# Optimization experiments

Hardware: AMD Instinct MI355X
Metric: run time of the kernel (lower is better)

## Reference

```python
"""Hybrid chunk-causal streaming-encoder block (1 layer) with parallel gated token mixers.

Inputs:
  x : (BATCH, SEQ, D_MODEL) float32 residual stream
  p : (DEPTH, BATCH, SEQ, 256) float32 per-layer input embeddings
  plus per-layer parameters stacked along a leading DEPTH axis and a final norm gain.
Output: (BATCH, SEQ, D_MODEL) float32.

Per layer:
  h = RMSNorm(x)
  one combined input projection h @ w_in -> [diff q | diff k | diff v | MLA c_q | MLA c_kv | MLA k_rope | gate A | gate B]
  branch A: differential attention (partial rotary on first quarter of head dims, theta 5e5)
  branch B: multi-head latent attention (low-rank q and kv, decoupled shared rotary key)
  each branch projected to D_MODEL, merged by per-channel sigmoid gates, one output projection, residual add
  SwiGLU FFN (pre-RMSNorm), residual add
  per-layer embedding: (p[i] @ w_ple) * sigmoid(RMSNorm(x) @ w_ple_gate + b), residual add
Final RMSNorm.
All attention is chunk-causal: key chunk index <= query chunk index (CHUNK = 64).
"""
import math
import jax, jax.numpy as jnp
from jax import lax
import numpy as np

D_MODEL = 1024
BATCH = 16
SEQ = 2048
DEPTH = 1

CHUNK = 64
Q_BLOCK = 128
NORM_EPS = 1e-6
NEG_INF = -1e30

DIFF_HEAD_DIM = 64
DIFF_HEADS = D_MODEL // (2 * DIFF_HEAD_DIM)
DIFF_V_DIM = 2 * DIFF_HEAD_DIM
DIFF_ROT_DIM = DIFF_HEAD_DIM // 4
ROPE_THETA = 500000.0

MLA_HEADS = 8
MLA_NOPE_DIM = 64
MLA_ROPE_DIM = 32
MLA_V_DIM = 64
MLA_Q_LORA = 3 * D_MODEL // 8
MLA_KV_LORA = D_MODEL // 4
MLA_ROPE_THETA = 10000.0

FFN_HIDDEN = ((8 * D_MODEL + 3 * 256 - 1) // (3 * 256)) * 256

PLE_DIM = 256

IN_SPLITS = (
    2 * DIFF_HEADS * DIFF_HEAD_DIM,
    2 * DIFF_HEADS * DIFF_HEAD_DIM,
    DIFF_HEADS * DIFF_V_DIM,
    MLA_Q_LORA,
    MLA_KV_LORA,
    MLA_ROPE_DIM,
    D_MODEL,
    D_MODEL,
)
IN_COLS = sum(IN_SPLITS)
IN_SPLIT_POINTS = [int(c) for c in np.cumsum(IN_SPLITS)[:-1]]


def rmsnorm(x, g):
    xf = x.astype(jnp.float32)
    y = xf * lax.rsqrt(jnp.mean(xf * xf, axis=-1, keepdims=True) + NORM_EPS)
    return (y * g.astype(jnp.float32)).astype(x.dtype)


def apply_rope(x, rot_dim, theta):
    """Rotary (rotate-half) on the first rot_dim channels of x: (B, S, H, d)."""
    seq = x.shape[1]
    half = rot_dim // 2
    pos = jnp.arange(seq, dtype=jnp.float32)
    inv_freq = theta ** (-(jnp.arange(0, rot_dim, 2, dtype=jnp.float32) / rot_dim))
    ang = pos[:, None] * inv_freq[None, :]
    cos = jnp.cos(ang)[None, :, None, :]
    sin = jnp.sin(ang)[None, :, None, :]
    xr = x[..., :rot_dim].astype(jnp.float32)
    x1, x2 = xr[..., :half], xr[..., half:]
    rot = jnp.concatenate([x1 * cos - x2 * sin, x2 * cos + x1 * sin], axis=-1).astype(x.dtype)
    return jnp.concatenate([rot, x[..., rot_dim:]], axis=-1)


def chunk_mask(q_start, seq):
    """(Q_BLOCK, seq) boolean: key chunk <= query chunk."""
    q_chunk = (q_start + jnp.arange(Q_BLOCK)) // CHUNK
    k_chunk = jnp.arange(seq) // CHUNK
    return k_chunk[None, :] <= q_chunk[:, None]


def masked_softmax(scores, mask):
    s = jnp.where(mask, scores.astype(jnp.float32), NEG_INF)
    return jax.nn.softmax(s, axis=-1)


def blocks_to_seq(o):
    """(NB, B, H, Q_BLOCK, d) -> (B, S, H, d)."""
    nb, b, h, qb, d = o.shape
    return jnp.transpose(o, (1, 0, 3, 2, 4)).reshape(b, nb * qb, h, d)


def diff_attention(q1, q2, k1, k2, v, lam):
    """q*, k*: (B, H, S, d); v: (B, H, S, 2d); lam: scalar. Returns (B, S, H, 2d)."""
    seq = q1.shape[2]
    scale = DIFF_HEAD_DIM ** -0.5

    def block(i):
        s0 = i * Q_BLOCK
        mask = chunk_mask(s0, seq)
        qb1 = lax.dynamic_slice_in_dim(q1, s0, Q_BLOCK, axis=2)
        qb2 = lax.dynamic_slice_in_dim(q2, s0, Q_BLOCK, axis=2)
        a1 = masked_softmax(jnp.einsum('bhqd,bhkd->bhqk', qb1, k1).astype(jnp.float32) * scale, mask)
        a2 = masked_softmax(jnp.einsum('bhqd,bhkd->bhqk', qb2, k2).astype(jnp.float32) * scale, mask)
        w = (a1 - lam * a2).astype(v.dtype)
        return jnp.einsum('bhqk,bhkd->bhqd', w, v)

    return blocks_to_seq(lax.map(block, jnp.arange(seq // Q_BLOCK)))


def mla_attention(q_nope, q_rope, k_nope, k_rope, v):
    """q_nope,k_nope: (B,H,S,dn); q_rope: (B,H,S,dr); k_rope: (B,S,dr) shared; v: (B,H,S,dv)."""
    seq = q_nope.shape[2]
    scale = (MLA_NOPE_DIM + MLA_ROPE_DIM) ** -0.5

    def block(i):
        s0 = i * Q_BLOCK
        mask = chunk_mask(s0, seq)
        qn = lax.dynamic_slice_in_dim(q_nope, s0, Q_BLOCK, axis=2)
        qr = lax.dynamic_slice_in_dim(q_rope, s0, Q_BLOCK, axis=2)
        s = (jnp.einsum('bhqd,bhkd->bhqk', qn, k_nope).astype(jnp.float32)
             + jnp.einsum('bhqr,bkr->bhqk', qr, k_rope).astype(jnp.float32)) * scale
        a = masked_softmax(s, mask).astype(v.dtype)
        return jnp.einsum('bhqk,bhkd->bhqd', a, v)

    return blocks_to_seq(lax.map(block, jnp.arange(seq // Q_BLOCK)))


def setup_inputs(seed: int = 0) -> dict:
    key = jax.random.key(seed)
    ks = jax.random.split(key, 32)
    f32 = jnp.float32

    def nrm(k, shape, scale):
        return jax.random.normal(k, shape, f32) * scale

    def gain(k, shape):
        return 1.0 + 0.05 * jax.random.normal(k, shape, f32)

    L, D = DEPTH, D_MODEL
    return {
        "x": nrm(ks[0], (BATCH, SEQ, D), 1.0),
        "p": nrm(ks[1], (DEPTH, BATCH, SEQ, PLE_DIM), 1.0),
        "attn_norm": gain(ks[2], (L, D)),
        "w_in": nrm(ks[3], (L, D, IN_COLS), D ** -0.5),
        "b_gate": nrm(ks[4], (L, 2, D), 0.1),
        "lam_q1": nrm(ks[5], (L, DIFF_HEAD_DIM), 0.1),
        "lam_k1": nrm(ks[6], (L, DIFF_HEAD_DIM), 0.1),
        "lam_q2": nrm(ks[7], (L, DIFF_HEAD_DIM), 0.1),
        "lam_k2": nrm(ks[8], (L, DIFF_HEAD_DIM), 0.1),
        "diff_subln": gain(ks[9], (L, DIFF_V_DIM)),
        "w_o_diff": nrm(ks[10], (L, DIFF_HEADS * DIFF_V_DIM, D), (DIFF_HEADS * DIFF_V_DIM) ** -0.5),
        "q_norm": gain(ks[11], (L, MLA_Q_LORA)),
        "w_uq": nrm(ks[12], (L, MLA_Q_LORA, MLA_HEADS * (MLA_NOPE_DIM + MLA_ROPE_DIM)), MLA_Q_LORA ** -0.5),
        "kv_norm": gain(ks[13], (L, MLA_KV_LORA)),
        "w_ukv": nrm(ks[14], (L, MLA_KV_LORA, MLA_HEADS * (MLA_NOPE_DIM + MLA_V_DIM)), MLA_KV_LORA ** -0.5),
        "w_o_mla": nrm(ks[15], (L, MLA_HEADS * MLA_V_DIM, D), (MLA_HEADS * MLA_V_DIM) ** -0.5),
        "w_out": nrm(ks[16], (L, D, D), D ** -0.5),
        "ffn_norm": gain(ks[17], (L, D)),
        "w_ffn_gate": nrm(ks[18], (L, D, FFN_HIDDEN), D ** -0.5),
        "w_ffn_up": nrm(ks[19], (L, D, FFN_HIDDEN), D ** -0.5),
        "w_ffn_down": nrm(ks[20], (L, FFN_HIDDEN, D), FFN_HIDDEN ** -0.5),
        "ple_norm": gain(ks[21], (L, D)),
        "w_ple_gate": nrm(ks[22], (L, D, D), D ** -0.5),
        "b_ple_gate": nrm(ks[23], (L, D), 0.1),
        "w_ple": nrm(ks[24], (L, PLE_DIM, D), PLE_DIM ** -0.5),
        "final_norm": gain(ks[25], (D,)),
    }


def reference(x, p, attn_norm, w_in, b_gate, lam_q1, lam_k1, lam_q2, lam_k2, diff_subln,
              w_o_diff, q_norm, w_uq, kv_norm, w_ukv, w_o_mla, w_out, ffn_norm,
              w_ffn_gate, w_ffn_up, w_ffn_down, ple_norm, w_ple_gate, b_ple_gate, w_ple,
              final_norm):
    B, S, _ = x.shape
    for i in range(DEPTH):
        h = rmsnorm(x, attn_norm[i])
        proj = jnp.einsum('bsd,dc->bsc', h, w_in[i])
        dq, dk, dv, cq, ckv, kr, ga, gb = jnp.split(proj, IN_SPLIT_POINTS, axis=-1)

        dq = apply_rope(dq.reshape(B, S, 2 * DIFF_HEADS, DIFF_HEAD_DIM), DIFF_ROT_DIM, ROPE_THETA)
        dk = apply_rope(dk.reshape(B, S, 2 * DIFF_HEADS, DIFF_HEAD_DIM), DIFF_ROT_DIM, ROPE_THETA)
        dq = jnp.transpose(dq.reshape(B, S, DIFF_HEADS, 2, DIFF_HEAD_DIM), (3, 0, 2, 1, 4))
        dk = jnp.transpose(dk.reshape(B, S, DIFF_HEADS, 2, DIFF_HEAD_DIM), (3, 0, 2, 1, 4))
        dv = jnp.transpose(dv.reshape(B, S, DIFF_HEADS, DIFF_V_DIM), (0, 2, 1, 3))
        lam_init = 0.8 - 0.6 * math.exp(-0.3 * i)
        lam = (jnp.exp(jnp.sum(lam_q1[i].astype(jnp.float32) * lam_k1[i].astype(jnp.float32)))
               - jnp.exp(jnp.sum(lam_q2[i].astype(jnp.float32) * lam_k2[i].astype(jnp.float32)))
               + lam_init)
        od = diff_attention(dq[0], dq[1], dk[0], dk[1], dv, lam)
        od = rmsnorm(od, diff_subln[i]) * (1.0 - lam_init)
        out_a = jnp.einsum('bsc,cd->bsd', od.reshape(B, S, DIFF_HEADS * DIFF_V_DIM), w_o_diff[i])

        q = jnp.einsum('bsr,rc->bsc', rmsnorm(cq, q_norm[i]), w_uq[i])
        q = q.reshape(B, S, MLA_HEADS, MLA_NOPE_DIM + MLA_ROPE_DIM)
        q_nope = jnp.transpose(q[..., :MLA_NOPE_DIM], (0, 2, 1, 3))
        q_rope = jnp.transpose(apply_rope(q[..., MLA_NOPE_DIM:], MLA_ROPE_DIM, MLA_ROPE_THETA), (0, 2, 1, 3))
        kv = jnp.einsum('bsr,rc->bsc', rmsnorm(ckv, kv_norm[i]), w_ukv[i])
        kv = kv.reshape(B, S, MLA_HEADS, MLA_NOPE_DIM + MLA_V_DIM)
        k_nope = jnp.transpose(kv[..., :MLA_NOPE_DIM], (0, 2, 1, 3))
        v_mla = jnp.transpose(kv[..., MLA_NOPE_DIM:], (0, 2, 1, 3))
        k_rope = apply_rope(kr[:, :, None, :], MLA_ROPE_DIM, MLA_ROPE_THETA)[:, :, 0, :]
        om = mla_attention(q_nope, q_rope, k_nope, k_rope, v_mla)
        out_b = jnp.einsum('bsc,cd->bsd', om.reshape(B, S, MLA_HEADS * MLA_V_DIM), w_o_mla[i])

        merged = jax.nn.sigmoid(ga + b_gate[i, 0]) * out_a + jax.nn.sigmoid(gb + b_gate[i, 1]) * out_b
        x = x + jnp.einsum('bsd,de->bse', merged, w_out[i])

        h = rmsnorm(x, ffn_norm[i])
        hid = jax.nn.silu(jnp.einsum('bsd,df->bsf', h, w_ffn_gate[i])) * jnp.einsum('bsd,df->bsf', h, w_ffn_up[i])
        x = x + jnp.einsum('bsf,fd->bsd', hid, w_ffn_down[i])

        h = rmsnorm(x, ple_norm[i])
        gate = jax.nn.sigmoid(jnp.einsum('bsd,de->bse', h, w_ple_gate[i]) + b_ple_gate[i])
        x = x + jnp.einsum('bsp,pd->bsd', p[i], w_ple[i]) * gate

    return rmsnorm(x, final_norm)
```

## Files before the change

### kernel.hip

```cpp
#include <hip/hip_runtime.h>
#include <hip/hip_cooperative_groups.h>
#include <cstdio>
#include <cstdint>
namespace cg = cooperative_groups;

constexpr int M_TOK = 32768, SEQ_LEN = 2048;
constexpr float NEPS = 1e-6f;
constexpr float LOG2E_F = 1.4426950408889634f;
constexpr float QS_D = 0.125f * LOG2E_F;
constexpr float QS_M = 0.10206207261596575f * LOG2E_F;
namespace pg8 {
#define PG8_LAS __attribute__((address_space(3)))
typedef unsigned short bf16_t;
typedef short bf16x8 __attribute__((ext_vector_type(8)));
typedef float f32x4 __attribute__((ext_vector_type(4)));
typedef unsigned u32x4 __attribute__((ext_vector_type(4)));
constexpr int BM = 256, BK = 64, HALF = 128, HTB = HALF * BK * 2  , STAGE_BYTES = 8 * HTB, NXCD = 8, WGM = 8;

__host__ __device__ __forceinline__ int lds_byte(int r, int c) { const int st = (r >> 4) * 2 + (c >> 5), rr = r & 15, cc = c & 31, ob = rr * 64 + cc * 2; return st * 1024 + (ob ^ (((ob >> 9) & 1) << 5)); }
__host__ __device__ __forceinline__ void stage_rc(int b, int& R, int& C) { const int st = b / 1024, sb = b % 1024, swz = sb ^ (((sb >> 9) & 1) << 5); R = (st >> 1) * 16 + swz / 64; C = (st & 1) * 32 + (swz % 64) / 2; }
__host__ __device__ __forceinline__ int perm32(int rho) { const int n = rho >> 4, i = rho & 15; return 8 * (i >> 2) + 4 * n + (i & 3); }

struct Unit { int pm, pn; };
struct Gemm { const bf16_t* A; const bf16_t* Bt; int M, N, K; };

struct StaticOrder {
    int nM, nN, nwg, G, c;
    __host__ __device__ void init(int M, int N, int G_, int c_) { nM = M / BM; nN = N / BM; nwg = nM * nN; G = G_; c = c_; }
    __host__ __device__ bool next(int i, Unit& u) const {
        const long L = (long)i * G + c; if (L >= nwg) return false;
        int wgid = (int)L; { const int q = nwg / NXCD, r = nwg % NXCD, xcd = wgid % NXCD, off = wgid / NXCD; wgid = (xcd < r ? xcd * (q + 1) : r * (q + 1) + (xcd - r) * q) + off; }
        const int nig = WGM * nN, gid = wgid / nig, fm = gid * WGM, gsz = (nM - fm) < WGM ? (nM - fm) : WGM;
        u.pm = fm + ((wgid % nig) % gsz); u.pn = (wgid % nig) / gsz; return true;
    }
    __device__ __forceinline__ void a_ready(const Unit&) const {}
    __device__ __forceinline__ void done(const Unit&) const {}
};

typedef unsigned u32x4 __attribute__((ext_vector_type(4)));
typedef unsigned u32x2 __attribute__((ext_vector_type(2)));
typedef float f32x2 __attribute__((ext_vector_type(2)));
typedef __bf16 bf16x2_t __attribute__((ext_vector_type(2)));
__device__ __forceinline__ unsigned pk2(float lo, float hi) { f32x2 v = {lo, hi}; bf16x2_t b = __builtin_convertvector(v, bf16x2_t); return __builtin_bit_cast(unsigned, b); }
__device__ __forceinline__ void st8(bf16_t* p, f32x4 a, f32x4 b) { u32x4 w; w.x = pk2(a[0], a[1]); w.y = pk2(a[2], a[3]); w.z = pk2(b[0], b[1]); w.w = pk2(b[2], b[3]); *(u32x4*)p = w; }
__device__ __forceinline__ void ld8(const bf16_t* p, f32x4& a, f32x4& b) { const u32x4 w = *(const u32x4*)p;
    a[0] = __uint_as_float(w.x << 16); a[1] = __uint_as_float(w.x & 0xffff0000u); a[2] = __uint_as_float(w.y << 16); a[3] = __uint_as_float(w.y & 0xffff0000u);
    b[0] = __uint_as_float(w.z << 16); b[1] = __uint_as_float(w.z & 0xffff0000u); b[2] = __uint_as_float(w.w << 16); b[3] = __uint_as_float(w.w & 0xffff0000u); }
__device__ __forceinline__ float sigm(float x) { return __builtin_amdgcn_rcpf(1.f + __expf(-x)); }
__device__ __forceinline__ f32x4 sigm4(f32x4 x) { f32x4 o; o[0] = sigm(x[0]); o[1] = sigm(x[1]); o[2] = sigm(x[2]); o[3] = sigm(x[3]); return o; }
__device__ __forceinline__ float quad_sum(float s) { s += __shfl_xor(s, 16); s += __shfl_xor(s, 32); return s; }
__device__ __forceinline__ float sq4(f32x4 v) { return (v[0] * v[0] + v[1] * v[1]) + (v[2] * v[2] + v[3] * v[3]); }
__device__ __forceinline__ f32x4 rope4(f32x4 v, f32x4 t) { f32x4 o; o[0] = v[0] * t[0] - v[1] * t[1]; o[1] = v[1] * t[0] + v[0] * t[1]; o[2] = v[2] * t[2] - v[3] * t[3]; o[3] = v[3] * t[2] + v[2] * t[3]; return o; }
#define EPI_FENCE() asm volatile("" ::: "memory")
#define EPI_LOOP_AM _Pragma("unroll") for (int ai = 0; ai < 2; ++ai) _Pragma("unroll") for (int m = 0; m < 4; ++m)

struct EpiInProj {
    static constexpr bool PERM = true, AFTER_DRAIN = false;
    bf16_t *QD, *KD, *VD, *SA, *SB, *CKV, *CQ, *KR; float *SSQ, *SSKV; const float* bgate; const float* tabD; const float* tabM;
    __device__ __forceinline__ void operator()(const f32x4 (&acc)[2][2][4][2], const Unit& u, int wr, int wc, int fr, int fq) const {
        const int pn = u.pn, rbase = u.pm * BM + wr * 64 + fr, lc = wc * 32 + fq * 8;
        if (pn < 8) {
            bf16_t* dst = (pn < 4 ? QD : KD) + (pn & 3) * 256 + lc; const float sc = pn < 4 ? QS_D : 1.f;
            const bool rp = ((wc & 1) == 0) && (fq < 2);
            EPI_LOOP_AM { const int row = rbase + ai * HALF + m * 16; f32x4 t0 = {1.f, 0.f, 1.f, 0.f}, t1 = t0;
                if (rp) { const f32x4* tp = (const f32x4*)(tabD + ((size_t)(row & (SEQ_LEN - 1)) * 8 + 4 * fq) * 2); t0 = tp[0]; t1 = tp[1]; }
#pragma unroll
                for (int bj = 0; bj < 2; ++bj) st8(dst + (size_t)row * 1024 + bj * HALF, rope4(acc[ai][bj][m][0], t0) * sc, rope4(acc[ai][bj][m][1], t1) * sc);
                EPI_FENCE(); }
        } else if (pn < 12) {
            bf16_t* dst = VD + (pn - 8) * 256 + lc;
// ... 43 lines not shown
                const f32x4* tp = (const f32x4*)(tb + (rp ? hl - 64 : 0)); const f32x4 t0 = rp ? tp[0] : id, t1 = rp ? tp[1] : id;
                st8(QM + (size_t)row * 768 + c0 + bj * HALF, rope4(acc[ai][bj][m][0] * rstd, t0), rope4(acc[ai][bj][m][1] * rstd, t1)); EPI_FENCE(); }
            }
    }
};
struct EpiKVUp {
    static constexpr bool PERM = true, AFTER_DRAIN = false;
    const float* SSKV; bf16_t* KVM;
    __device__ __forceinline__ void operator()(const f32x4 (&acc)[2][2][4][2], const Unit& u, int wr, int wc, int fr, int fq) const {
        const int rbase = u.pm * BM + wr * 64 + fr, c0 = u.pn * BM + wc * 32 + fq * 8;
        EPI_LOOP_AM { const int row = rbase + ai * HALF + m * 16;
            const f32x4 s0 = *(const f32x4*)(SSKV + (size_t)row * 4);
            const float rstd = __builtin_amdgcn_rsqf(((s0[0] + s0[1]) + (s0[2] + s0[3])) * (1.f / 256.f) + NEPS);
#pragma unroll
            for (int bj = 0; bj < 2; ++bj) st8(KVM + (size_t)row * 1024 + c0 + bj * HALF, acc[ai][bj][m][0] * rstd, acc[ai][bj][m][1] * rstd);
            EPI_FENCE(); }
    }
};
struct EpiOutA {
    static constexpr bool PERM = true, AFTER_DRAIN = false;
    const bf16_t* SA; bf16_t* T;
    __device__ __forceinline__ void operator()(const f32x4 (&acc)[2][2][4][2], const Unit& u, int wr, int wc, int fr, int fq) const {
        const int rbase = u.pm * BM + wr * 64 + fr, c0 = u.pn * BM + wc * 32 + fq * 8;
        EPI_LOOP_AM { const int row = rbase + ai * HALF + m * 16;
#pragma unroll
            for (int bj = 0; bj < 2; ++bj) { const size_t o = (size_t)row * 1024 + c0 + bj * HALF; f32x4 g0, g1; ld8(SA + o, g0, g1);
                st8(T + o, acc[ai][bj][m][0] * g0, acc[ai][bj][m][1] * g1); }
            EPI_FENCE(); }
    }
};
struct EpiOutB {
    static constexpr bool PERM = true, AFTER_DRAIN = false;
    const bf16_t* SB; const bf16_t* T; bf16_t* MG;
    __device__ __forceinline__ void operator()(const f32x4 (&acc)[2][2][4][2], const Unit& u, int wr, int wc, int fr, int fq) const {
        const int rbase = u.pm * BM + wr * 64 + fr, c0 = u.pn * BM + wc * 32 + fq * 8;
        EPI_LOOP_AM { const int row = rbase + ai * HALF + m * 16;
#pragma unroll
            for (int bj = 0; bj < 2; ++bj) { const size_t o = (size_t)row * 1024 + c0 + bj * HALF; f32x4 g0, g1; ld8(SB + o, g0, g1);
                f32x4 t0, t1; ld8(T + o, t0, t1);
                st8(MG + o, t0 + acc[ai][bj][m][0] * g0, t1 + acc[ai][bj][m][1] * g1); }
            EPI_FENCE(); }
    }
};
template <bool RES_BF16> struct EpiResid {
    static constexpr bool PERM = true, AFTER_DRAIN = false;
    const void* res; bf16_t* xb; float* SS;
    __device__ __forceinline__ void operator()(const f32x4 (&acc)[2][2][4][2], const Unit& u, int wr, int wc, int fr, int fq) const {
        const int rbase = u.pm * BM + wr * 64 + fr, c0 = u.pn * BM + wc * 32 + fq * 8;
        EPI_LOOP_AM { const int row = rbase + ai * HALF + m * 16; float s = 0.f;
#pragma unroll
            for (int bj = 0; bj < 2; ++bj) { const size_t o = (size_t)row * 1024 + c0 + bj * HALF; f32x4 r0, r1;
                if (RES_BF16) ld8((const bf16_t*)res + o, r0, r1); else { r0 = *(const f32x4*)((const float*)res + o); r1 = *(const f32x4*)((const float*)res + o + 4); }
                const f32x4 v0 = r0 + acc[ai][bj][m][0], v1 = r1 + acc[ai][bj][m][1];
                st8(xb + o, v0, v1); s += sq4(v0) + sq4(v1); }
            s = quad_sum(s); if (fq == 0) SS[(size_t)row * 16 + u.pn * 4 + wc] = s;
            EPI_FENCE(); }
    }
};
__device__ __forceinline__ float rstd16(const float* ss) { const f32x4 a = *(const f32x4*)ss, b = *(const f32x4*)(ss + 4), c = *(const f32x4*)(ss + 8), d = *(const f32x4*)(ss + 12);
    const f32x4 t = (a + b) + (c + d); return __builtin_amdgcn_rsqf(((t[0] + t[1]) + (t[2] + t[3])) * (1.f / 1024.f) + NEPS); }
struct EpiSwiGLU {
    static constexpr bool PERM = true, AFTER_DRAIN = false;
    const float* SS; bf16_t* HID;
    __device__ __forceinline__ void operator()(const f32x4 (&acc)[2][2][4][2], const Unit& u, int wr, int wc, int fr, int fq) const {
        const int rbase = u.pm * BM + wr * 64 + fr, c0 = u.pn * HALF + wc * 32 + fq * 8;
        EPI_LOOP_AM { const int row = rbase + ai * HALF + m * 16; const float rstd = rstd16(SS + (size_t)row * 16);
            const f32x4 g0 = acc[ai][0][m][0] * rstd, g1 = acc[ai][0][m][1] * rstd, u0 = acc[ai][1][m][0] * rstd, u1 = acc[ai][1][m][1] * rstd;
            st8(HID + (size_t)row * 2816 + c0, g0 * sigm4(g0) * u0, g1 * sigm4(g1) * u1);
            EPI_FENCE(); }
    }
};
struct EpiPleA {
    static constexpr bool PERM = true, AFTER_DRAIN = false;
    bf16_t* T;
    __device__ __forceinline__ void operator()(const f32x4 (&acc)[2][2][4][2], const Unit& u, int wr, int wc, int fr, int fq) const {
        const int rbase = u.pm * BM + wr * 64 + fr, c0 = u.pn * BM + wc * 32 + fq * 8;
        EPI_LOOP_AM { const int row = rbase + ai * HALF + m * 16;
#pragma unroll
            for (int bj = 0; bj < 2; ++bj) st8(T + (size_t)row * 1024 + c0 + bj * HALF, acc[ai][bj][m][0], acc[ai][bj][m][1]); }
    }
};
struct EpiPleB {
    static constexpr bool PERM = true, AFTER_DRAIN = false;
    const float* SS2; const float* bias; const bf16_t* X2; const bf16_t* T2; bf16_t* X3; float* SS3;
    __device__ __forceinline__ void operator()(const f32x4 (&acc)[2][2][4][2], const Unit& u, int wr, int wc, int fr, int fq) const {
        const int rbase = u.pm * BM + wr * 64 + fr, c0 = u.pn * BM + wc * 32 + fq * 8;
        EPI_LOOP_AM { const int row = rbase + ai * HALF + m * 16; const float rstd = rstd16(SS2 + (size_t)row * 16); float s = 0.f; EPI_FENCE();
#pragma unroll
            for (int bj = 0; bj < 2; ++bj) { const size_t o = (size_t)row * 1024 + c0 + bj * HALF;
                const f32x4 b0 = *(const f32x4*)(bias + c0 + bj * HALF), b1 = *(const f32x4*)(bias + c0 + bj * HALF + 4);
                f32x4 x0, x1, t0, t1; ld8(X2 + o, x0, x1); ld8(T2 + o, t0, t1);
                const f32x4 v0 = x0 + t0 * sigm4(acc[ai][bj][m][0] * rstd + b0), v1 = x1 + t1 * sigm4(acc[ai][bj][m][1] * rstd + b1);
                st8(X3 + o, v0, v1); s += sq4(v0) + sq4(v1); EPI_FENCE(); }
            s = quad_sum(s); if (fq == 0) SS3[(size_t)row * 16 + u.pn * 4 + wc] = s;
            EPI_FENCE(); }
    }
};
template <class Epi, class Sched, bool ALIGN_EPI = false, bool SP2 = false>
__device__ __forceinline__ void gemm_phase(PG8_LAS unsigned char* lds, const Gemm g, const Sched& S, const Epi& E) {
    int tid_ = threadIdx.x; asm volatile("" : "+v"(tid_)); const int tid = tid_, wid = __builtin_amdgcn_readfirstlane(tid >> 6), lane = tid & 63, wr = wid >> 2, wc = wid & 3, fr = lane & 15, fq = lane >> 4;
    const int K = g.K, nt = K / BK;
    unsigned voffA[2], voffB[2];
#pragma unroll
    for (int i = 0; i < 2; ++i) { int R, C; stage_rc(tid * 16 + i * 8192, R, C); const int Rb = Epi::PERM ? ((R & ~31) + perm32(R & 31)) : R;
        voffA[i] = (unsigned)(R * K + C) * 2u; voffB[i] = (unsigned)(Rb * K + C) * 2u; }
    const size_t kstep = (size_t)(BK * 2);
    const size_t hstep = (size_t)HALF * K * 2;
    const size_t tstep = 2 * hstep;
    const unsigned ldsw = (unsigned)wid * 1024u;
    const int aoff = lds_byte(wr * 64 + fr, fq * 8), boff = lds_byte(wc * 32 + fr, fq * 8);
#define PG8_SA(b, h) (((b) * 2 + (h)) * HTB)
#define PG8_SB(b, h) ((4 + (b) * 2 + (h)) * HTB)
#define PG8_STAGE(bufoff, gbase, voff) do { _Pragma("unroll") for (int _i = 0; _i < 2; ++_i) \
        __builtin_amdgcn_global_load_lds((const unsigned*)((const char*)(gbase) + (voff)[_i]), (PG8_LAS unsigned*)(lds + (bufoff) + ldsw + _i * 8192), 16, 0, 0); } while (0)
#define PG8_LDA(dst, b, h) do { _Pragma("unroll") for (int m = 0; m < 4; ++m) _Pragma("unroll") for (int k = 0; k < 2; ++k) dst[m][k] = *(const PG8_LAS bf16x8*)(lds + PG8_SA(b, h) + aoff + m * 2048 + k * 1024); } while (0)
#define PG8_LDB(dst, b, h) do { _Pragma("unroll") for (int n = 0; n < 2; ++n) _Pragma("unroll") for (int k = 0; k < 2; ++k) dst[n][k] = *(const PG8_LAS bf16x8*)(lds + PG8_SB(b, h) + boff + n * 2048 + k * 1024); } while (0)
#define PG8_MMA(ai, bj, At, Bt) do { __builtin_amdgcn_s_setprio(1); _Pragma("unroll") for (int m = 0; m < 4; ++m) _Pragma("unroll") for (int n = 0; n < 2; ++n) _Pragma("unroll") for (int k = 0; k < 2; ++k) \
// ... 208 lines not shown
}
__device__ __forceinline__ void mla_unit(ATT_LAS char* lds, int b, int h, int qb, const bf16_t* QM, const bf16_t* KVM, const bf16_t* KR, bf16_t* OM) {
    int tid_ = threadIdx.x; asm volatile("" : "+v"(tid_)); const int tid = tid_, lane = tid & 63, wid = __builtin_amdgcn_readfirstlane(tid >> 6), r32 = lane & 31, hi = lane >> 5;
    const size_t row0 = (size_t)b * SEQ_LEN, qrow = row0 + qb * 256 + wid * 32 + r32;
    const int NT = 4 * qb + 4, myNT = 4 * qb + (wid >> 1) + 1;
    f32x16 o[2]; float li;
    attn_pass<96, 64, true>(lds, QM + qrow * 768 + h * 96 + hi * 8, KVM + row0 * 1024 + h * 128, KR + row0 * 32, KVM + row0 * 1024 + h * 128 + 64, NT, myNT, o, li);
    bf16_t* op = OM + qrow * 512 + h * 64 + 4 * hi;
#pragma unroll
    for (int i = 0; i < 2; ++i)
#pragma unroll
        for (int rq = 0; rq < 4; ++rq) { const int dv = 32 * i + 8 * rq;
            u32x2 w; w.x = pg8::pk2(o[i][4 * rq] * li, o[i][4 * rq + 1] * li); w.y = pg8::pk2(o[i][4 * rq + 2] * li, o[i][4 * rq + 3] * li);
            *(u32x2*)(op + dv) = w; }
}
}
#define LAS __attribute__((address_space(3)))
typedef unsigned short bf16;
typedef float f32x4 __attribute__((ext_vector_type(4)));
typedef unsigned v4u __attribute__((ext_vector_type(4)));
typedef unsigned v2u __attribute__((ext_vector_type(2)));
constexpr int NWAVES = 8, LDS_BYTES = 147456;
constexpr size_t MiB = 1ull << 20;
constexpr size_t WS_TABD = 0, WS_TABM = 128 * 1024, WS_LAM = 384 * 1024;
constexpr size_t WS_SSQ = 1 * MiB, WS_SSKV = 2 * MiB, WS_SS1 = 3 * MiB, WS_SS2 = 5 * MiB, WS_SS3 = 7 * MiB;
constexpr size_t WS_WIN = 10 * MiB, WS_WGU = WS_WIN + 5888ull * 1024 * 2, WS_WDN = WS_WGU + 5632ull * 1024 * 2, WS_WOD = WS_WDN + 1024ull * 2816 * 2, WS_WOUT = WS_WOD + 2 * MiB,
                 WS_WPG = WS_WOUT + 2 * MiB, WS_WOM = WS_WPG + 2 * MiB, WS_WUQ = WS_WOM + 1 * MiB, WS_WUKV = WS_WUQ + 768ull * 384 * 2, WS_WPLE = WS_WUKV + 1024ull * 256 * 2, WS_WEND = WS_WPLE + 1024ull * 256 * 2;
static_assert(WS_WEND <= 47 * MiB, "weights");
constexpr size_t WS_PB = 47 * MiB;
constexpr size_t WS_XN = 64 * MiB, WS_QM = 64 * MiB, WS_X1B = 64 * MiB;
constexpr size_t WS_QD = 128 * MiB, WS_KD = 192 * MiB, WS_VD = 256 * MiB, WS_KVM = 320 * MiB;
constexpr size_t WS_T = 192 * MiB, WS_MG = 320 * MiB;
constexpr size_t WS_HID = 128 * MiB, WS_X2B = 304 * MiB;
constexpr size_t WS_X3B = 384 * MiB, WS_T2B = 448 * MiB;
constexpr size_t WS_CKV = 384 * MiB, WS_CQ = 400 * MiB, WS_KR = 424 * MiB, WS_OM = 426 * MiB;
constexpr size_t WS_END = 512 * MiB;

struct Args {
    const float *x, *p, *attn_norm, *w_in, *b_gate, *lam_q1, *lam_k1, *lam_q2, *lam_k2, *diff_subln, *w_o_diff, *q_norm, *w_uq, *kv_norm, *w_ukv, *w_o_mla, *w_out, *ffn_norm,
        *w_ffn_gate, *w_ffn_up, *w_ffn_down, *ple_norm, *w_ple_gate, *b_ple_gate, *w_ple, *final_norm;
    float* out; unsigned char* ws;
};

__device__ __forceinline__ float wave_sum(float v) {
#pragma unroll
    for (int o = 1; o < 64; o <<= 1) v += __shfl_xor(v, o);
    return v;
}
__device__ __forceinline__ void wprep_item(int kind, const float* W, const float* W2, int ld, int K, int Nout, const float* gain, bf16* WT, int item, LAS float* scr, int lane) {
    const int nnb = Nout / 64, kb = item / nnb, nb = item % nnb, k0 = kb * 64, n0 = nb * 64, n = n0 + lane;
    const float* base = W; int col = n;
    if (kind == 1) {
        if (n < 2048) { const int hl = n & 63; col = (n & ~63) + (hl < 16 ? ((hl & 1) ? (hl >> 1) + 8 : (hl >> 1)) : hl); }
        else if (n < 3072) col = n;
        else if (n < 5120) col = 3744 + (n - 3072);
        else if (n < 5376) col = 3456 + (n - 5120);
        else if (n < 5760) col = 3072 + (n - 5376);
        else if (n < 5792) { const int hl = n - 5760; col = 3712 + ((hl & 1) ? (hl >> 1) + 16 : (hl >> 1)); }
        else col = -1;
// ... 42 lines not shown
#define HID WSP(bf16, WS_HID)
#define X2B WSP(bf16, WS_X2B)
#define CKV WSP(bf16, WS_CKV)
#define CQ WSP(bf16, WS_CQ)
#define KR WSP(bf16, WS_KR)
#define OM WSP(bf16, WS_OM)
#define TBUF WSP(bf16, WS_T)
#define X3B WSP(bf16, WS_X3B)
#define T2B WSP(bf16, WS_T2B)
#define SA ((bf16*)a.out)
#define SB ((bf16*)a.out + (size_t)M_TOK * 1024)
template <class E> __device__ __forceinline__ void run_gemm(LAS unsigned char* lds, const bf16* A, const bf16* Bt, int N, int K, const E& e) {
    asm volatile("" : "+s"(K));
    pg8::Gemm g{A, Bt, M_TOK, N, K}; pg8::StaticOrder S; S.init(M_TOK, N, (int)gridDim.x, (int)blockIdx.x);
    pg8::gemm_phase<E, pg8::StaticOrder, true, true>(lds, g, S, e);
}

__global__ void __launch_bounds__(NWAVES * 64, 2) fwd_megakernel(Args a) {
    extern __shared__ __attribute__((aligned(16))) unsigned char lds_raw[];
    cg::grid_group grid = cg::this_grid();
    LAS unsigned char* lds = (LAS unsigned char*)lds_raw;
    int tid0_ = threadIdx.x; asm volatile("" : "+v"(tid0_)); const int tid = tid0_, lane = tid & 63, wave = __builtin_amdgcn_readfirstlane(tid >> 6);
    const int G = gridDim.x, gw = blockIdx.x * NWAVES + wave, NGW = G * NWAVES;
#if !defined(SKIP_P0)
    {
        LAS float* scr = (LAS float*)(lds + wave * 16640);
        constexpr int I0 = 16 * 92, I1 = I0 + 16 * 88, I2 = I1 + 44 * 16, I3 = I2 + 256, I4 = I3 + 256, I5 = I4 + 256, I6 = I5 + 128, I7 = I6 + 72, I8 = I7 + 64, I9 = I8 + 64;
        for (int it = gw; it < I9; it += NGW) {
            if (it < I0)      wprep_item(1, a.w_in, nullptr, 5792, 1024, 5888, nullptr, Win, it, scr, lane);
            else if (it < I1) wprep_item(3, a.w_ffn_gate, a.w_ffn_up, 2816, 1024, 5632, a.ffn_norm, Wgu, it - I0, scr, lane);
            else if (it < I2) wprep_item(0, a.w_ffn_down, nullptr, 1024, 2816, 1024, nullptr, Wdn, it - I1, scr, lane);
            else if (it < I3) wprep_item(0, a.w_o_diff, nullptr, 1024, 1024, 1024, nullptr, Wod, it - I2, scr, lane);
            else if (it < I4) wprep_item(0, a.w_out, nullptr, 1024, 1024, 1024, nullptr, Wout, it - I3, scr, lane);
            else if (it < I5) wprep_item(0, a.w_ple_gate, nullptr, 1024, 1024, 1024, a.ple_norm, Wpg, it - I4, scr, lane);
            else if (it < I6) wprep_item(0, a.w_o_mla, nullptr, 1024, 512, 1024, nullptr, Wom, it - I5, scr, lane);
            else if (it < I7) wprep_item(2, a.w_uq, nullptr, 768, 384, 768, a.q_norm, Wuq, it - I6, scr, lane);
            else if (it < I8) wprep_item(0, a.w_ukv, nullptr, 1024, 256, 1024, a.kv_norm, Wukv, it - I7, scr, lane);
            else              wprep_item(0, a.w_ple, nullptr, 1024, 256, 1024, nullptr, Wple, it - I8, scr, lane);
        }
        for (int r0 = gw * 4; r0 < M_TOK; r0 += NGW * 4) {
            f32x4 v[4][4]; float s[4];
#pragma unroll
            for (int q = 0; q < 4; ++q) { const f32x4* xr = (const f32x4*)(a.x + (size_t)(r0 + q) * 1024) + lane; s[q] = 0.f;
#pragma unroll
                for (int j = 0; j < 4; ++j) v[q][j] = xr[64 * j]; }
#pragma unroll
// ... 2 lines not shown
                for (int j = 0; j < 4; ++j) s[q] += pg8::sq4(v[q][j]);
                const float rstd = __builtin_amdgcn_rsqf(wave_sum(s[q]) * (1.f / 1024.f) + NEPS);
                v2u* o8 = (v2u*)(XN + (size_t)(r0 + q) * 1024) + lane;
#pragma unroll
                for (int j = 0; j < 4; ++j) { const f32x4 g = ((const f32x4*)a.attn_norm)[lane + 64 * j]; const f32x4 y = v[q][j] * rstd * g; v2u w; w.x = pg8::pk2(y[0], y[1]); w.y = pg8::pk2(y[2], y[3]); o8[64 * j] = w; } }
        }
        { const int gt = blockIdx.x * 512 + tid, GT = G * 512;
          for (int i = gt; i < M_TOK * 256 / 8; i += GT) { const f32x4 p0 = ((const f32x4*)a.p)[2 * i], p1 = ((const f32x4*)a.p)[2 * i + 1]; pg8::st8(PB + (size_t)i * 8, p0, p1); }
          for (int i = gt; i < 2048 * 24; i += GT) {
              const int pos = i / 24, f = i % 24; const bool dm = f < 8; const int fi = dm ? f : f - 8;
              const float invf = dm ? __builtin_amdgcn_exp2f(-18.931568569324174f * (float)fi * 0.125f) : __builtin_amdgcn_exp2f(-13.287712379549449f * (float)fi * 0.0625f);
              const float ang = (float)pos * invf; const double rev = (double)ang * 0.15915494309189535; const float fr = (float)(rev - floor(rev));
              const float cs = __builtin_amdgcn_cosf(fr), sn = __builtin_amdgcn_sinf(fr);
              float* dst = dm ? tabD + ((size_t)pos * 8 + fi) * 2 : tabM + ((size_t)pos * 16 + fi) * 2; dst[0] = cs; dst[1] = sn;
          }
          if (blockIdx.x == 0 && wave == 0) { const float s1 = wave_sum(a.lam_q1[lane] * a.lam_k1[lane]), s2 = wave_sum(a.lam_q2[lane] * a.lam_k2[lane]); if (lane == 0) lamp[0] = __expf(s1) - __expf(s2) + 0.2f; }
        }
    }
    grid.sync();
    #endif

#if !defined(SKIP_P1)
    { pg8::EpiInProj e{QD, KD, VD, SA, SB, CKV, CQ, KR, SSQ, SSKV, a.b_gate, tabD, tabM}; run_gemm(lds, XN, Win, 5888, 1024, e); }
    grid.sync();
    #endif

#if !defined(SKIP_P2)
    { pg8::EpiQUp e{SSQ, tabM, QM}; run_gemm(lds, CQ, Wuq, 768, 384, e); }
    { pg8::EpiKVUp e{SSKV, KVM}; run_gemm(lds, CKV, Wukv, 1024, 256, e); }
    grid.sync();
    #endif

#if !defined(SKIP_P3)
    {
        const float lam = lamp[0];
        for (int i = blockIdx.x; i < 2048; i += G) {
            const int type = i >> 10, rem = i & 1023, j = rem >> 8, half = (rem >> 7) & 1, bh = rem & 127;
            const int qb = half ? (j == 0 ? 6 : j == 1 ? 4 : j == 2 ? 3 : 1) : (j == 0 ? 7 : j == 1 ? 5 : j == 2 ? 2 : 0);
            if (type == 0) att::diff_unit((ATT_LAS char*)lds, bh >> 3, bh & 7, qb, QD, KD, VD, QD, a.diff_subln, lam);
            else           att::mla_unit((ATT_LAS char*)lds, bh >> 3, bh & 7, qb, QM, KVM, KR, OM);
        }
    }
    grid.sync();
    #endif

#if !defined(SKIP_P4)
    { pg8::EpiOutA e{SA, TBUF}; run_gemm(lds, QD, Wod, 1024, 1024, e); }
    { pg8::EpiOutB e{SB, TBUF, MG}; run_gemm(lds, OM, Wom, 1024, 512, e); }
    grid.sync();
    #endif

#if !defined(SKIP_P5)
    { pg8::EpiResid<false> e{a.x, X1B, SS1}; run_gemm(lds, MG, Wout, 1024, 1024, e); }
    grid.sync();
    #endif

#if !defined(SKIP_P6)
    { pg8::EpiSwiGLU e{SS1, HID}; run_gemm(lds, X1B, Wgu, 5632, 1024, e); }
    grid.sync();
    #endif

#if !defined(SKIP_P7)
    { pg8::EpiResid<true> e{X1B, X2B, SS2}; run_gemm(lds, HID, Wdn, 1024, 2816, e); }
    grid.sync();
    #endif

#if !defined(SKIP_P8)
    { pg8::EpiPleA e{T2B}; run_gemm(lds, PB, Wple, 1024, 256, e); }
    { pg8::EpiPleB e{SS2, a.b_ple_gate, X2B, T2B, X3B, SS3}; run_gemm(lds, X2B, Wpg, 1024, 1024, e); }
    grid.sync();
    #endif

#if !defined(SKIP_P9)
    { int t9_ = threadIdx.x; asm volatile("" : "+v"(t9_)); const int lane = t9_ & 63, gw = blockIdx.x * NWAVES + __builtin_amdgcn_readfirstlane(t9_ >> 6), NGW = gridDim.x * NWAVES;
    for (int r0 = gw * 4; r0 < M_TOK; r0 += NGW * 4) {
        v4u w[4][2]; float s[4];
#pragma unroll
        for (int q = 0; q < 4; ++q) { const v4u* xr = (const v4u*)(X3B + (size_t)(r0 + q) * 1024) + lane; w[q][0] = xr[0]; w[q][1] = xr[64]; s[q] = (lane < 16) ? SS3[(size_t)(r0 + q) * 16 + lane] : 0.f; }
#pragma unroll
        for (int q = 0; q < 4; ++q) { const float rstd = __builtin_amdgcn_rsqf(wave_sum(s[q]) * (1.f / 1024.f) + NEPS);
#pragma unroll
            for (int j = 0; j < 2; ++j) { const int c = (lane + 64 * j) * 8; const f32x4 g0 = *(const f32x4*)(a.final_norm + c), g1 = *(const f32x4*)(a.final_norm + c + 4); const v4u ww = w[q][j];
                f32x4 x0, x1; x0[0] = __uint_as_float(ww.x << 16); x0[1] = __uint_as_float(ww.x & 0xffff0000u); x0[2] = __uint_as_float(ww.y << 16); x0[3] = __uint_as_float(ww.y & 0xffff0000u);
                x1[0] = __uint_as_float(ww.z << 16); x1[1] = __uint_as_float(ww.z & 0xffff0000u); x1[2] = __uint_as_float(ww.w << 16); x1[3] = __uint_as_float(ww.w & 0xffff0000u);
                float* o = a.out + (size_t)(r0 + q) * 1024 + c; *(f32x4*)o = x0 * rstd * g0; *(f32x4*)(o + 4) = x1 * rstd * g1; } }
    } }
#endif
}

extern "C" void kernel_launch(void* const* d_in, const int* in_sizes, int n_in, void* d_out, int out_size, void* d_ws, size_t ws_size, hipStream_t stream) {
    static int grid = 0;
    if (grid == 0) {
        if (n_in != 26 || out_size != M_TOK * 1024 || ws_size < WS_END) { fprintf(stderr, "kernel_launch: unexpected shapes (n_in %d out %d ws %zu)\n", n_in, out_size, ws_size); grid = -1; return; }
        int dev = 0, cus = 0, per_cu = 0;
        (void)hipGetDevice(&dev); (void)hipDeviceGetAttribute(&cus, hipDeviceAttributeMultiprocessorCount, dev);
        (void)hipFuncSetAttribute((const void*)fwd_megakernel, hipFuncAttributeMaxDynamicSharedMemorySize, LDS_BYTES);
        if (hipOccupancyMaxActiveBlocksPerMultiprocessor(&per_cu, (const void*)fwd_megakernel, NWAVES * 64, LDS_BYTES) != hipSuccess || per_cu < 1) per_cu = 1;
        (void)hipGetLastError();
        grid = cus * per_cu;
    }
    if (grid < 0) return;
    Args a{};
    const float** f = (const float**)&a;
    for (int i = 0; i < 26; ++i) f[i] = (const float*)d_in[i];
    a.out = (float*)d_out; a.ws = (unsigned char*)d_ws;
    void* args[] = {&a};
    hipError_t e = hipLaunchCooperativeKernel((const void*)fwd_megakernel, dim3(grid), dim3(NWAVES * 64), args, LDS_BYTES, stream);
    if (e != hipSuccess) fprintf(stderr, "cooperative launch failed: %s (grid %d)\n", hipGetErrorString(e), grid);
}
```

Baseline: 2.119 ms.

## Replace grid.sync with hierarchical per-XCD barrier and batch epilogue loads

Replaces the cooperative-groups grid-wide sync between megakernel phases with a custom two-level barrier. Blocks first arrive on a per-XCD counter, then one leader per XCD arrives on a top-level counter, with spin timeouts and a memset reset before each launch. Separately, several GEMM epilogues now issue all their global loads for a row group before doing any math, to overlap memory latency. The custom barrier adds hand-written memory-ordering logic and a timeout path that could break correctness if it misfires.

```diff
diff --git a/kernel.hip b/kernel.hip
--- a/kernel.hip
+++ b/kernel.hip
@@ -46,6 +46,9 @@
 __device__ __forceinline__ void ld8(const bf16_t* p, f32x4& a, f32x4& b) { const u32x4 w = *(const u32x4*)p;
     a[0] = __uint_as_float(w.x << 16); a[1] = __uint_as_float(w.x & 0xffff0000u); a[2] = __uint_as_float(w.y << 16); a[3] = __uint_as_float(w.y & 0xffff0000u);
     b[0] = __uint_as_float(w.z << 16); b[1] = __uint_as_float(w.z & 0xffff0000u); b[2] = __uint_as_float(w.w << 16); b[3] = __uint_as_float(w.w & 0xffff0000u); }
+__device__ __forceinline__ void up8(const u32x4 w, f32x4& a, f32x4& b) {
+    a[0] = __uint_as_float(w.x << 16); a[1] = __uint_as_float(w.x & 0xffff0000u); a[2] = __uint_as_float(w.y << 16); a[3] = __uint_as_float(w.y & 0xffff0000u);
+    b[0] = __uint_as_float(w.z << 16); b[1] = __uint_as_float(w.z & 0xffff0000u); b[2] = __uint_as_float(w.w << 16); b[3] = __uint_as_float(w.w & 0xffff0000u); }
 __device__ __forceinline__ float sigm(float x) { return __builtin_amdgcn_rcpf(1.f + __expf(-x)); }
 __device__ __forceinline__ f32x4 sigm4(f32x4 x) { f32x4 o; o[0] = sigm(x[0]); o[1] = sigm(x[1]); o[2] = sigm(x[2]); o[3] = sigm(x[3]); return o; }
 __device__ __forceinline__ float quad_sum(float s) { s += __shfl_xor(s, 16); s += __shfl_xor(s, 32); return s; }
@@ -135,10 +138,17 @@
     const bf16_t* SA; bf16_t* T;
     __device__ __forceinline__ void operator()(const f32x4 (&acc)[2][2][4][2], const Unit& u, int wr, int wc, int fr, int fq) const {
         const int rbase = u.pm * BM + wr * 64 + fr, c0 = u.pn * BM + wc * 32 + fq * 8;
-        EPI_LOOP_AM { const int row = rbase + ai * HALF + m * 16;
-#pragma unroll
-            for (int bj = 0; bj < 2; ++bj) { const size_t o = (size_t)row * 1024 + c0 + bj * HALF; f32x4 g0, g1; ld8(SA + o, g0, g1);
-                st8(T + o, acc[ai][bj][m][0] * g0, acc[ai][bj][m][1] * g1); }
+#pragma unroll
+        for (int ai = 0; ai < 2; ++ai) { u32x4 g[4][2];
+#pragma unroll
+            for (int m = 0; m < 4; ++m)
+#pragma unroll
+                for (int bj = 0; bj < 2; ++bj) g[m][bj] = *(const u32x4*)(SA + (size_t)(rbase + ai * HALF + m * 16) * 1024 + c0 + bj * HALF);
+            EPI_FENCE();
+#pragma unroll
+            for (int m = 0; m < 4; ++m)
+#pragma unroll
+                for (int bj = 0; bj < 2; ++bj) { f32x4 g0, g1; up8(g[m][bj], g0, g1); st8(T + (size_t)(rbase + ai * HALF + m * 16) * 1024 + c0 + bj * HALF, acc[ai][bj][m][0] * g0, acc[ai][bj][m][1] * g1); }
             EPI_FENCE(); }
     }
 };
@@ -147,11 +157,18 @@
     const bf16_t* SB; const bf16_t* T; bf16_t* MG;
     __device__ __forceinline__ void operator()(const f32x4 (&acc)[2][2][4][2], const Unit& u, int wr, int wc, int fr, int fq) const {
         const int rbase = u.pm * BM + wr * 64 + fr, c0 = u.pn * BM + wc * 32 + fq * 8;
-        EPI_LOOP_AM { const int row = rbase + ai * HALF + m * 16;
-#pragma unroll
-            for (int bj = 0; bj < 2; ++bj) { const size_t o = (size_t)row * 1024 + c0 + bj * HALF; f32x4 g0, g1; ld8(SB + o, g0, g1);
-                f32x4 t0, t1; ld8(T + o, t0, t1);
-                st8(MG + o, t0 + acc[ai][bj][m][0] * g0, t1 + acc[ai][bj][m][1] * g1); }
+#pragma unroll
+        for (int ai = 0; ai < 2; ++ai) { u32x4 g[4][2], t[4][2];
+#pragma unroll
+            for (int m = 0; m < 4; ++m)
+#pragma unroll
+                for (int bj = 0; bj < 2; ++bj) { const size_t o = (size_t)(rbase + ai * HALF + m * 16) * 1024 + c0 + bj * HALF; g[m][bj] = *(const u32x4*)(SB + o); t[m][bj] = *(const u32x4*)(T + o); }
+            EPI_FENCE();
+#pragma unroll
+            for (int m = 0; m < 4; ++m)
+#pragma unroll
+                for (int bj = 0; bj < 2; ++bj) { f32x4 g0, g1, t0, t1; up8(g[m][bj], g0, g1); up8(t[m][bj], t0, t1);
+                    st8(MG + (size_t)(rbase + ai * HALF + m * 16) * 1024 + c0 + bj * HALF, t0 + acc[ai][bj][m][0] * g0, t1 + acc[ai][bj][m][1] * g1); }
             EPI_FENCE(); }
     }
 };
@@ -160,14 +177,39 @@
     const void* res; bf16_t* xb; float* SS;
     __device__ __forceinline__ void operator()(const f32x4 (&acc)[2][2][4][2], const Unit& u, int wr, int wc, int fr, int fq) const {
         const int rbase = u.pm * BM + wr * 64 + fr, c0 = u.pn * BM + wc * 32 + fq * 8;
-        EPI_LOOP_AM { const int row = rbase + ai * HALF + m * 16; float s = 0.f;
-#pragma unroll
-            for (int bj = 0; bj < 2; ++bj) { const size_t o = (size_t)row * 1024 + c0 + bj * HALF; f32x4 r0, r1;
-                if (RES_BF16) ld8((const bf16_t*)res + o, r0, r1); else { r0 = *(const f32x4*)((const float*)res + o); r1 = *(const f32x4*)((const float*)res + o + 4); }
-                const f32x4 v0 = r0 + acc[ai][bj][m][0], v1 = r1 + acc[ai][bj][m][1];
-                st8(xb + o, v0, v1); s += sq4(v0) + sq4(v1); }
-            s = quad_sum(s); if (fq == 0) SS[(size_t)row * 16 + u.pn * 4 + wc] = s;
-            EPI_FENCE(); }
+        if constexpr (RES_BF16) {
+#pragma unroll
+            for (int ai = 0; ai < 2; ++ai) { u32x4 r[4][2];
+#pragma unroll
+                for (int m = 0; m < 4; ++m)
+#pragma unroll
+                    for (int bj = 0; bj < 2; ++bj) r[m][bj] = *(const u32x4*)((const bf16_t*)res + (size_t)(rbase + ai * HALF + m * 16) * 1024 + c0 + bj * HALF);
+                EPI_FENCE();
+#pragma unroll
+                for (int m = 0; m < 4; ++m) { const int row = rbase + ai * HALF + m * 16; float s = 0.f;
+#pragma unroll
+                    for (int bj = 0; bj < 2; ++bj) { f32x4 r0, r1; up8(r[m][bj], r0, r1); const f32x4 v0 = r0 + acc[ai][bj][m][0], v1 = r1 + acc[ai][bj][m][1];
+                        st8(xb + (size_t)row * 1024 + c0 + bj * HALF, v0, v1); s += sq4(v0) + sq4(v1); }
+                    s = quad_sum(s); if (fq == 0) SS[(size_t)row * 16 + u.pn * 4 + wc] = s; }
+                EPI_FENCE(); }
+        } else {
+#pragma unroll
+            for (int ai = 0; ai < 2; ++ai)
+#pragma unroll
+                for (int mp = 0; mp < 2; ++mp) { f32x4 r[2][2][2];
+#pragma unroll
+                    for (int mm = 0; mm < 2; ++mm)
+#pragma unroll
+                        for (int bj = 0; bj < 2; ++bj) { const float* p = (const float*)res + (size_t)(rbase + ai * HALF + (2 * mp + mm) * 16) * 1024 + c0 + bj * HALF; r[mm][bj][0] = *(const f32x4*)p; r[mm][bj][1] = *(const f32x4*)(p + 4); }
+                    EPI_FENCE();
+#pragma unroll
+                    for (int mm = 0; mm < 2; ++mm) { const int m = 2 * mp + mm, row = rbase + ai * HALF + m * 16; float s = 0.f;
+#pragma unroll
+                        for (int bj = 0; bj < 2; ++bj) { const f32x4 v0 = r[mm][bj][0] + acc[ai][bj][m][0], v1 = r[mm][bj][1] + acc[ai][bj][m][1];
+                            st8(xb + (size_t)row * 1024 + c0 + bj * HALF, v0, v1); s += sq4(v0) + sq4(v1); }
+                        s = quad_sum(s); if (fq == 0) SS[(size_t)row * 16 + u.pn * 4 + wc] = s; }
+                    EPI_FENCE(); }
+        }
     }
 };
 __device__ __forceinline__ float rstd16(const float* ss) { const f32x4 a = *(const f32x4*)ss, b = *(const f32x4*)(ss + 4), c = *(const f32x4*)(ss + 8), d = *(const f32x4*)(ss + 12);
@@ -198,14 +240,24 @@
     const float* SS2; const float* bias; const bf16_t* X2; const bf16_t* T2; bf16_t* X3; float* SS3;
     __device__ __forceinline__ void operator()(const f32x4 (&acc)[2][2][4][2], const Unit& u, int wr, int wc, int fr, int fq) const {
         const int rbase = u.pm * BM + wr * 64 + fr, c0 = u.pn * BM + wc * 32 + fq * 8;
-        EPI_LOOP_AM { const int row = rbase + ai * HALF + m * 16; const float rstd = rstd16(SS2 + (size_t)row * 16); float s = 0.f; EPI_FENCE();
-#pragma unroll
-            for (int bj = 0; bj < 2; ++bj) { const size_t o = (size_t)row * 1024 + c0 + bj * HALF;
-                const f32x4 b0 = *(const f32x4*)(bias + c0 + bj * HALF), b1 = *(const f32x4*)(bias + c0 + bj * HALF + 4);
-                f32x4 x0, x1, t0, t1; ld8(X2 + o, x0, x1); ld8(T2 + o, t0, t1);
-                const f32x4 v0 = x0 + t0 * sigm4(acc[ai][bj][m][0] * rstd + b0), v1 = x1 + t1 * sigm4(acc[ai][bj][m][1] * rstd + b1);
-                st8(X3 + o, v0, v1); s += sq4(v0) + sq4(v1); EPI_FENCE(); }
-            s = quad_sum(s); if (fq == 0) SS3[(size_t)row * 16 + u.pn * 4 + wc] = s;
+#pragma unroll
+        for (int ai = 0; ai < 2; ++ai)
+#pragma unroll
+          for (int mp = 0; mp < 2; ++mp) { u32x4 x[2][2], t[2][2]; float rs[2];
+#pragma unroll
+            for (int mm = 0; mm < 2; ++mm) { const int row = rbase + ai * HALF + (2 * mp + mm) * 16;
+#pragma unroll
+                for (int bj = 0; bj < 2; ++bj) { const size_t o = (size_t)row * 1024 + c0 + bj * HALF; x[mm][bj] = *(const u32x4*)(X2 + o); t[mm][bj] = *(const u32x4*)(T2 + o); }
+                rs[mm] = rstd16(SS2 + (size_t)row * 16); }
+            EPI_FENCE();
+#pragma unroll
+            for (int mm = 0; mm < 2; ++mm) { const int m = 2 * mp + mm, row = rbase + ai * HALF + m * 16; float s = 0.f;
+#pragma unroll
+                for (int bj = 0; bj < 2; ++bj) { const f32x4 b0 = *(const f32x4*)(bias + c0 + bj * HALF), b1 = *(const f32x4*)(bias + c0 + bj * HALF + 4);
+                    f32x4 x0, x1, t0, t1; up8(x[mm][bj], x0, x1); up8(t[mm][bj], t0, t1);
+                    const f32x4 v0 = x0 + t0 * sigm4(acc[ai][bj][m][0] * rs[mm] + b0), v1 = x1 + t1 * sigm4(acc[ai][bj][m][1] * rs[mm] + b1);
+                    st8(X3 + (size_t)row * 1024 + c0 + bj * HALF, v0, v1); s += sq4(v0) + sq4(v1); }
+                s = quad_sum(s); if (fq == 0) SS3[(size_t)row * 16 + u.pn * 4 + wc] = s; }
             EPI_FENCE(); }
     }
 };
@@ -460,7 +512,7 @@
 typedef unsigned v2u __attribute__((ext_vector_type(2)));
 constexpr int NWAVES = 8, LDS_BYTES = 147456;
 constexpr size_t MiB = 1ull << 20;
-constexpr size_t WS_TABD = 0, WS_TABM = 128 * 1024, WS_LAM = 384 * 1024;
+constexpr size_t WS_TABD = 0, WS_TABM = 128 * 1024, WS_LAM = 384 * 1024, WS_BAR = 512 * 1024;
 constexpr size_t WS_SSQ = 1 * MiB, WS_SSKV = 2 * MiB, WS_SS1 = 3 * MiB, WS_SS2 = 5 * MiB, WS_SS3 = 7 * MiB;
 constexpr size_t WS_WIN = 10 * MiB, WS_WGU = WS_WIN + 5888ull * 1024 * 2, WS_WDN = WS_WGU + 5632ull * 1024 * 2, WS_WOD = WS_WDN + 1024ull * 2816 * 2, WS_WOUT = WS_WOD + 2 * MiB,
                  WS_WPG = WS_WOUT + 2 * MiB, WS_WOM = WS_WPG + 2 * MiB, WS_WUQ = WS_WOM + 1 * MiB, WS_WUKV = WS_WUQ + 768ull * 384 * 2, WS_WPLE = WS_WUKV + 1024ull * 256 * 2, WS_WEND = WS_WPLE + 1024ull * 256 * 2;
@@ -473,6 +525,74 @@
 constexpr size_t WS_X3B = 384 * MiB, WS_T2B = 448 * MiB;
 constexpr size_t WS_CKV = 384 * MiB, WS_CQ = 400 * MiB, WS_KR = 424 * MiB, WS_OM = 426 * MiB;
 constexpr size_t WS_END = 512 * MiB;
+
+#define XB_TMO      128
+#define XB_XCNT(j)  (256  + 64 * (j))
+#define XB_XSUB(j)  (1280 + 64 * (j))
+#define XB_XGEN(j)  (2304 + 64 * (j))
+#define XB_TOP      3328
+#define XB_TOPGEN   3392
+#define XCD_BAR_WORDS 3456
+#define XB_SPIN_CAP (1u << 18)
+
+__device__ __forceinline__ unsigned xb_ld(unsigned* p)              { return __hip_atomic_load(p, __ATOMIC_RELAXED, __HIP_MEMORY_SCOPE_AGENT); }
+__device__ __forceinline__ unsigned xb_add(unsigned* p, unsigned v) { return __hip_atomic_fetch_add(p, v, __ATOMIC_RELAXED, __HIP_MEMORY_SCOPE_AGENT); }
+__device__ __forceinline__ unsigned xb_xcc_id() { return (unsigned)__builtin_amdgcn_s_getreg((3 << 11) | 20) & 0xFu; }
+#define XB_SPIN(cond, bar) do { unsigned _sp = 0; while (cond) { __builtin_amdgcn_s_sleep(1); \
+    if ((++_sp & 255u) == 0u) { if (xb_ld(&(bar)[XB_TMO])) break; if (_sp > XB_SPIN_CAP) { atomicAdd(&(bar)[XB_TMO], 1u); break; } } } } while (0)
+
+struct XcdBarrier {
+    unsigned* bar; unsigned x;
+    volatile LAS unsigned* st;
+};
+
+__device__ __forceinline__ XcdBarrier xcd_barrier_post(unsigned* bar, volatile LAS unsigned* st) {
+    XcdBarrier b; b.bar = bar; b.x = xb_xcc_id(); b.st = st;
+    if (threadIdx.x == 0) (void)xb_add(&bar[XB_XCNT(b.x)], 1u);
+    return b;
+}
+__device__ __forceinline__ void xcd_barrier_complete(unsigned* bar, unsigned x, unsigned& nloc, unsigned& nx) {
+    const unsigned G = gridDim.x * gridDim.y * gridDim.z;
+    unsigned sum, cnt, mine, sp = 0u;
+    for (;;) {
+        sum = 0u; cnt = 0u; mine = 0u;
+#pragma unroll
+        for (unsigned j = 0; j < 16; ++j) { const unsigned c = xb_ld(&bar[XB_XCNT(j)]); sum += c; cnt += (c > 0u) ? 1u : 0u; mine = (j == x) ? c : mine; }
+        if (sum == G) break;
+        __builtin_amdgcn_s_sleep(1);
+        if ((++sp & 255u) == 0u) { if (xb_ld(&bar[XB_TMO])) break; if (sp > XB_SPIN_CAP) { atomicAdd(&bar[XB_TMO], 1u); break; } }
+    }
+    nloc = mine > 0u ? mine : 1u; nx = cnt > 0u ? cnt : 1u;
+}
+
+__device__ __forceinline__ void xcd_barrier(const XcdBarrier& b) {
+    asm volatile("s_waitcnt vmcnt(0)" ::: "memory");
+    __syncthreads();
+    if (threadIdx.x == 0) {
+        unsigned* bar = b.bar;
+        __builtin_amdgcn_s_waitcnt(0);
+        unsigned nloc = b.st[0], nx = b.st[1];
+        if (nloc == 0u) { xcd_barrier_complete(bar, b.x, nloc, nx); b.st[0] = nloc; b.st[1] = nx; }
+        const unsigned old = xb_add(&bar[XB_XSUB(b.x)], 1u);
+        const unsigned gen = old / nloc;
+        if (old + 1u == (gen + 1u) * nloc) {
+            __builtin_amdgcn_fence(__ATOMIC_RELEASE, "agent");
+            asm volatile("s_waitcnt vmcnt(0)" ::: "memory");
+            const unsigned og = xb_add(&bar[XB_TOP], 1u);
+            const unsigned tg = og / nx;
+            if (og + 1u == (tg + 1u) * nx) xb_add(&bar[XB_TOPGEN], 1u);
+            else XB_SPIN(xb_ld(&bar[XB_TOPGEN]) == tg, bar);
+            __builtin_amdgcn_fence(__ATOMIC_ACQUIRE, "agent");
+            xb_add(&bar[XB_XGEN(b.x)], 1u);
+            asm volatile("s_waitcnt vmcnt(0)" ::: "memory");
+        } else {
+            XB_SPIN(xb_ld(&bar[XB_XGEN(b.x)]) == gen, bar);
+            __builtin_amdgcn_fence(__ATOMIC_ACQUIRE, "agent");
+            asm volatile("s_waitcnt vmcnt(0)" ::: "memory");
+        }
+    }
+    __syncthreads();
+}
 
 struct Args {
     const float *x, *p, *attn_norm, *w_in, *b_gate, *lam_q1, *lam_k1, *lam_q2, *lam_k2, *diff_subln, *w_o_diff, *q_norm, *w_uq, *kv_norm, *w_ukv, *w_o_mla, *w_out, *ffn_norm,
@@ -561,6 +681,10 @@
     LAS unsigned char* lds = (LAS unsigned char*)lds_raw;
     int tid0_ = threadIdx.x; asm volatile("" : "+v"(tid0_)); const int tid = tid0_, lane = tid & 63, wave = __builtin_amdgcn_readfirstlane(tid >> 6);
     const int G = gridDim.x, gw = blockIdx.x * NWAVES + wave, NGW = G * NWAVES;
+    volatile LAS unsigned* bst = (volatile LAS unsigned*)(lds + (LDS_BYTES - 64));
+    if (tid < 2) bst[tid] = 0u;
+    __syncthreads();
+    const XcdBarrier xbar = xcd_barrier_post((unsigned*)(a.ws + WS_BAR), bst);
 #if !defined(SKIP_P0)
     {
         LAS float* scr = (LAS float*)(lds + wave * 16640);
@@ -609,13 +733,13 @@
 
 #if !defined(SKIP_P1)
     { pg8::EpiInProj e{QD, KD, VD, SA, SB, CKV, CQ, KR, SSQ, SSKV, a.b_gate, tabD, tabM}; run_gemm(lds, XN, Win, 5888, 1024, e); }
-    grid.sync();
+    xcd_barrier(xbar);
     #endif
 
 #if !defined(SKIP_P2)
     { pg8::EpiQUp e{SSQ, tabM, QM}; run_gemm(lds, CQ, Wuq, 768, 384, e); }
     { pg8::EpiKVUp e{SSKV, KVM}; run_gemm(lds, CKV, Wukv, 1024, 256, e); }
-    grid.sync();
+    xcd_barrier(xbar);
     #endif
 
 #if !defined(SKIP_P3)
@@ -628,34 +752,34 @@
             else           att::mla_unit((ATT_LAS char*)lds, bh >> 3, bh & 7, qb, QM, KVM, KR, OM);
         }
     }
-    grid.sync();
+    xcd_barrier(xbar);
     #endif
 
 #if !defined(SKIP_P4)
     { pg8::EpiOutA e{SA, TBUF}; run_gemm(lds, QD, Wod, 1024, 1024, e); }
     { pg8::EpiOutB e{SB, TBUF, MG}; run_gemm(lds, OM, Wom, 1024, 512, e); }
-    grid.sync();
+    xcd_barrier(xbar);
     #endif
 
 #if !defined(SKIP_P5)
     { pg8::EpiResid<false> e{a.x, X1B, SS1}; run_gemm(lds, MG, Wout, 1024, 1024, e); }
-    grid.sync();
+    xcd_barrier(xbar);
     #endif
 
 #if !defined(SKIP_P6)
     { pg8::EpiSwiGLU e{SS1, HID}; run_gemm(lds, X1B, Wgu, 5632, 1024, e); }
-    grid.sync();
+    xcd_barrier(xbar);
     #endif
 
 #if !defined(SKIP_P7)
     { pg8::EpiResid<true> e{X1B, X2B, SS2}; run_gemm(lds, HID, Wdn, 1024, 2816, e); }
-    grid.sync();
+    xcd_barrier(xbar);
     #endif
 
 #if !defined(SKIP_P8)
     { pg8::EpiPleA e{T2B}; run_gemm(lds, PB, Wple, 1024, 256, e); }
     { pg8::EpiPleB e{SS2, a.b_ple_gate, X2B, T2B, X3B, SS3}; run_gemm(lds, X2B, Wpg, 1024, 1024, e); }
-    grid.sync();
+    xcd_barrier(xbar);
     #endif
 
 #if !defined(SKIP_P9)
@@ -691,6 +815,7 @@
     const float** f = (const float**)&a;
     for (int i = 0; i < 26; ++i) f[i] = (const float*)d_in[i];
     a.out = (float*)d_out; a.ws = (unsigned char*)d_ws;
+    (void)hipMemsetAsync((char*)d_ws + WS_BAR, 0, 16384, stream);
     void* args[] = {&a};
     hipError_t e = hipLaunchCooperativeKernel((const void*)fwd_megakernel, dim3(grid), dim3(NWAVES * 64), args, LDS_BYTES, stream);
     if (e != hipSuccess) fprintf(stderr, "cooperative launch failed: %s (grid %d)\n", hipGetErrorString(e), grid);
```

Result: faster. 1.936 ms (-8.6%).
